# Optimization experiments

Hardware: AMD Instinct MI355X
Metric: run time of the kernel (lower is better)

## Reference

```python
import math
import jax
import jax.numpy as jnp
from jax import lax
import numpy as np

D_MODEL = 1024
BATCH = 4
SEQ = 8192
DEPTH = 2

GRID_W = 64
CTX_LEN = 256
MLA_HEADS = 8
MLA_Q_RANK = 256
MLA_KV_RANK = 128
MLA_NOPE = 64
MLA_ROPE = 32
MLA_V = 64
MLA_QK = MLA_NOPE + MLA_ROPE
MLA_W = MLA_HEADS * MLA_V
SWA_HEADS = 8
SWA_KV_HEADS = 2
SWA_DIM = 64
SWA_W = SWA_HEADS * SWA_DIM
WINDOW = 128
DIFF_HEADS = 4
DIFF_DIM = 64
DIFF_W = DIFF_HEADS * 2 * DIFF_DIM
D_FF = 4 * D_MODEL
N_MOD = 6
Q_BLOCK = 128
ROPE_BASE = 10000.0
EPS = 1e-6
NEG_INF = -1e30
MLA_SCALE = MLA_QK ** -0.5
SWA_SCALE = SWA_DIM ** -0.5
DIFF_SCALE = DIFF_DIM ** -0.5
IN_SPLITS = (MLA_Q_RANK, MLA_KV_RANK, MLA_ROPE,
             SWA_HEADS * SWA_DIM, SWA_KV_HEADS * SWA_DIM, SWA_KV_HEADS * SWA_DIM,
             DIFF_W, DIFF_W, DIFF_W,
             D_MODEL, D_MODEL, D_MODEL)
IN_COLS = sum(IN_SPLITS)


def rms_norm(x, g):
    xf = x.astype(jnp.float32)
    y = xf * lax.rsqrt(jnp.mean(xf * xf, axis=-1, keepdims=True) + EPS)
    return (y * g.astype(jnp.float32)).astype(x.dtype)


def modulate(x, shift, scale):
    return x * (1.0 + scale) + shift


def axial_rope_tables(n_tokens, rot_dim):
    rows = n_tokens // GRID_W
    row = jnp.repeat(jnp.arange(rows), GRID_W).astype(jnp.float32)
    col = jnp.tile(jnp.arange(GRID_W), rows).astype(jnp.float32)
    half = rot_dim // 2
    freqs = ROPE_BASE ** (-jnp.arange(0, half, 2, dtype=jnp.float32) / half)
    ar = row[:, None] * freqs
    ac = col[:, None] * freqs
    return (jnp.cos(ar), jnp.sin(ar), jnp.cos(ac), jnp.sin(ac))


def _rotate_half(x, cos, sin):
    n = x.shape[-1] // 2
    x1, x2 = x[..., :n], x[..., n:]
    cos = cos[:, None, :].astype(x.dtype)
    sin = sin[:, None, :].astype(x.dtype)
    return jnp.concatenate([x1 * cos - x2 * sin, x2 * cos + x1 * sin], axis=-1)


def axial_rope(x, tab):
    cr, sr, cc, sc = tab
    half = x.shape[-1] // 2
    return jnp.concatenate([_rotate_half(x[..., :half], cr, sr),
                            _rotate_half(x[..., half:], cc, sc)], axis=-1)


def split_columns(proj):
    cuts = np.cumsum(IN_SPLITS)[:-1].tolist()
    return jnp.split(proj, cuts, axis=-1)


def prep_stream(proj, rope_mla, rope_hd, g_q_lora, w_uq, g_kv_lora, w_ukv,
                g_mla_q, g_mla_k, g_swa_q, g_swa_k, g_diff_q, g_diff_k):
    B, L = proj.shape[:2]
    q_lat, kv_lat, k_pe, sq, sk, sv, dq, dk, dv, ga, gb, gc = split_columns(proj)
    mq = (rms_norm(q_lat, g_q_lora) @ w_uq).reshape(B, L, MLA_HEADS, MLA_QK)
    kv = (rms_norm(kv_lat, g_kv_lora) @ w_ukv).reshape(B, L, MLA_HEADS, MLA_NOPE + MLA_V)
    k_pe = jnp.broadcast_to(k_pe[:, :, None, :], (B, L, MLA_HEADS, MLA_ROPE))
    mk = jnp.concatenate([kv[..., :MLA_NOPE], k_pe], axis=-1)
    mv = kv[..., MLA_NOPE:]
    mq = rms_norm(mq, g_mla_q)
    mk = rms_norm(mk, g_mla_k)
    sq = rms_norm(sq.reshape(B, L, SWA_HEADS, SWA_DIM), g_swa_q)
    sk = rms_norm(sk.reshape(B, L, SWA_KV_HEADS, SWA_DIM), g_swa_k)
    sv = sv.reshape(B, L, SWA_KV_HEADS, SWA_DIM)
    dq = rms_norm(dq.reshape(B, L, 2 * DIFF_HEADS, DIFF_DIM), g_diff_q)
    dk = rms_norm(dk.reshape(B, L, 2 * DIFF_HEADS, DIFF_DIM), g_diff_k)
    dv = dv.reshape(B, L, DIFF_HEADS, 2 * DIFF_DIM)
    if rope_mla is not None:
        mq = jnp.concatenate([mq[..., :MLA_NOPE], axial_rope(mq[..., MLA_NOPE:], rope_mla)], axis=-1)
        mk = jnp.concatenate([mk[..., :MLA_NOPE], axial_rope(mk[..., MLA_NOPE:], rope_mla)], axis=-1)
        sq = axial_rope(sq, rope_hd)
        sk = axial_rope(sk, rope_hd)
        dq = axial_rope(dq, rope_hd)
        dk = axial_rope(dk, rope_hd)
    dq = dq.reshape(B, L, DIFF_HEADS, 2, DIFF_DIM)
    dk = dk.reshape(B, L, DIFF_HEADS, 2, DIFF_DIM)
    return {"mla": (mq, mk, mv), "swa": (sq, sk, sv),
            "diff": (dq[..., 0, :], dq[..., 1, :], dk[..., 0, :], dk[..., 1, :], dv),
            "gates": (ga, gb, gc)}


def sweep_query_blocks(fn, qs):
    B, L = qs[0].shape[:2]
    nb = L // Q_BLOCK
    blocks = tuple(jnp.swapaxes(q.reshape((B, nb, Q_BLOCK) + q.shape[2:]), 0, 1) for q in qs)
    out = lax.map(lambda a: fn(a[0], a[1]), (blocks, jnp.arange(nb)))
    return jnp.swapaxes(out, 0, 1).reshape((B, L) + out.shape[3:])


def mla_attend(q, k, v):
    s = jnp.einsum('bqhd,bkhd->bhqk', q, k).astype(jnp.float32) * MLA_SCALE
    p = jax.nn.softmax(s, axis=-1)
    return jnp.einsum('bhqk,bkhd->bqhd', p.astype(v.dtype), v)


def diff_attend(q1, q2, k1, k2, v, lam):
    s1 = jnp.einsum('bqhd,bkhd->bhqk', q1, k1).astype(jnp.float32) * DIFF_SCALE
    s2 = jnp.einsum('bqhd,bkhd->bhqk', q2, k2).astype(jnp.float32) * DIFF_SCALE
    p = jax.nn.softmax(s1, axis=-1) - lam * jax.nn.softmax(s2, axis=-1)
    return jnp.einsum('bhqk,bkhd->bqhd', p.astype(v.dtype), v)


def gqa_sink_attend(q, k, v, sink, valid):
    B, Lq, H, d = q.shape
    kvh = k.shape[2]
    G = H // kvh
    qg = q.reshape(B, Lq, kvh, G, d)
    s = jnp.einsum('bqkgd,bjkd->bkgqj', qg, k).astype(jnp.float32) * SWA_SCALE
    if valid is not None:
        s = jnp.where(valid, s, NEG_INF)
    sink_col = jnp.broadcast_to(sink.astype(jnp.float32).reshape(kvh, G)[None, :, :, None, None],
                                s.shape[:-1] + (1,))
    p = jax.nn.softmax(jnp.concatenate([s, sink_col], axis=-1), axis=-1)[..., :-1]
    o = jnp.einsum('bkgqj,bjkd->bqkgd', p.astype(v.dtype), v)
    return o.reshape(B, Lq, H, d)


def latent_mixers(lat, ctp, sink, lam):
    mq, mk, mv = lat["mla"]
    _, cmk, cmv = ctp["mla"]
    mk_all = jnp.concatenate([cmk, mk], axis=1)
    mv_all = jnp.concatenate([cmv, mv], axis=1)
    y_mla = sweep_query_blocks(lambda qb, b: mla_attend(qb[0], mk_all, mv_all), (mq,))
    sq, sk, sv = lat["swa"]
    _, csk, csv = ctp["swa"]
    L = sq.shape[1]
    n_ctx = csk.shape[1]
    pad = ((0, 0), (Q_BLOCK, Q_BLOCK), (0, 0), (0, 0))
    kp = jnp.pad(sk, pad)
    vp = jnp.pad(sv, pad)

    def swa_block(qb, b):
        start = b * Q_BLOCK
        kw = lax.dynamic_slice_in_dim(kp, start, 3 * Q_BLOCK, axis=1)
        vw = lax.dynamic_slice_in_dim(vp, start, 3 * Q_BLOCK, axis=1)
        qpos = start + jnp.arange(Q_BLOCK)
        kpos = start - Q_BLOCK + jnp.arange(3 * Q_BLOCK)
        win = (jnp.abs(qpos[:, None] - kpos[None, :]) <= WINDOW) & (kpos[None, :] >= 0) & (kpos[None, :] < L)
        valid = jnp.concatenate([jnp.ones((Q_BLOCK, n_ctx), dtype=bool), win], axis=1)
        return gqa_sink_attend(qb[0], jnp.concatenate([csk, kw], axis=1),
                               jnp.concatenate([csv, vw], axis=1), sink, valid)

    y_swa = sweep_query_blocks(swa_block, (sq,))
    q1, q2, k1, k2, dv = lat["diff"]
    _, _, ck1, ck2, cdv = ctp["diff"]
    k1_all = jnp.concatenate([ck1, k1], axis=1)
    k2_all = jnp.concatenate([ck2, k2], axis=1)
    dv_all = jnp.concatenate([cdv, dv], axis=1)
    y_diff = sweep_query_blocks(lambda qb, b: diff_attend(qb[0], qb[1], k1_all, k2_all, dv_all, lam), (q1, q2))
    return y_mla, y_swa, y_diff


def context_mixers(ctp, sink, lam):
    mq, mk, mv = ctp["mla"]
    sq, sk, sv = ctp["swa"]
    q1, q2, k1, k2, dv = ctp["diff"]
    return (mla_attend(mq, mk, mv), gqa_sink_attend(sq, sk, sv, sink, None),
            diff_attend(q1, q2, k1, k2, dv, lam))


def merge_branches(ys, gates, g_diff_sub, lam_init, w_up_mla, w_up_swa, w_up_diff, w_o):
    y_mla, y_swa, y_diff = ys
    ga, gb, gc = gates
    B, L = y_mla.shape[:2]
    y_diff = rms_norm(y_diff, g_diff_sub) * (1.0 - lam_init)
    m = (jax.nn.sigmoid(ga) * (y_mla.reshape(B, L, MLA_W) @ w_up_mla)
         + jax.nn.sigmoid(gb) * (y_swa.reshape(B, L, SWA_W) @ w_up_swa)
         + jax.nn.sigmoid(gc) * (y_diff.reshape(B, L, DIFF_W) @ w_up_diff))
    return m @ w_o


def sq_relu_mlp(h, w_in, w_out):
    return jnp.square(jax.nn.relu(h @ w_in)) @ w_out


def setup_inputs(seed: int = 0) -> dict:
    key = jax.random.key(seed)
    ks = jax.random.split(key, 31)
    f32 = jnp.float32

    def nrm(i, shape, scale):
        return jax.random.normal(ks[i], shape, f32) * scale

    def gain(i, shape):
        return 1.0 + 0.05 * jax.random.normal(ks[i], shape, f32)

    D = D_MODEL
    return {
        "x": nrm(0, (BATCH, SEQ, D), 1.0),
        "c": nrm(1, (BATCH, D), 1.0),
        "ctx": nrm(2, (BATCH, CTX_LEN, D), 1.0),
        "c_ctx": nrm(3, (D,), 1.0),
        "w_mod": nrm(4, (DEPTH, D, N_MOD * D), 0.5 * D ** -0.5),
        "b_mod": nrm(5, (DEPTH, N_MOD * D), 0.01),
        "g_norm_attn": gain(6, (DEPTH, D)),
        "g_norm_mlp": gain(7, (DEPTH, D)),
        "w_in": nrm(8, (DEPTH, D, IN_COLS), D ** -0.5),
        "g_q_lora": gain(9, (DEPTH, MLA_Q_RANK)),
        "w_uq": nrm(10, (DEPTH, MLA_Q_RANK, MLA_HEADS * MLA_QK), MLA_Q_RANK ** -0.5),
        "g_kv_lora": gain(11, (DEPTH, MLA_KV_RANK)),
        "w_ukv": nrm(12, (DEPTH, MLA_KV_RANK, MLA_HEADS * (MLA_NOPE + MLA_V)), MLA_KV_RANK ** -0.5),
        "g_mla_q": gain(13, (DEPTH, MLA_QK)),
        "g_mla_k": gain(14, (DEPTH, MLA_QK)),
        "w_up_mla": nrm(15, (DEPTH, MLA_W, D), MLA_W ** -0.5),
        "g_swa_q": gain(16, (DEPTH, SWA_DIM)),
        "g_swa_k": gain(17, (DEPTH, SWA_DIM)),
        "swa_sink": nrm(18, (DEPTH, SWA_HEADS), 0.5),
        "w_up_swa": nrm(19, (DEPTH, SWA_W, D), SWA_W ** -0.5),
        "g_diff_q": gain(20, (DEPTH, DIFF_DIM)),
        "g_diff_k": gain(21, (DEPTH, DIFF_DIM)),
        "lambda_q1": nrm(22, (DEPTH, DIFF_DIM), 0.1),
        "lambda_k1": nrm(23, (DEPTH, DIFF_DIM), 0.1),
        "lambda_q2": nrm(24, (DEPTH, DIFF_DIM), 0.1),
        "lambda_k2": nrm(25, (DEPTH, DIFF_DIM), 0.1),
        "g_diff_sub": gain(26, (DEPTH, 2 * DIFF_DIM)),
        "w_up_diff": nrm(27, (DEPTH, DIFF_W, D), DIFF_W ** -0.5),
        "w_o": nrm(28, (DEPTH, D, D), D ** -0.5),
        "w_mlp_in": nrm(29, (DEPTH, D, D_FF), D ** -0.5),
        "w_mlp_out": nrm(30, (DEPTH, D_FF, D), D_FF ** -0.5),
    }


def reference(x, c, ctx, c_ctx, w_mod, b_mod, g_norm_attn, g_norm_mlp, w_in,
# ... rest of the reference not shown
```

## Files before the change

### kernel.hip

```cpp
#include <hip/hip_runtime.h>
#include <hip/hip_cooperative_groups.h>
#include <cstdio>
#include <cstdint>
namespace cg = cooperative_groups;

typedef unsigned short bf16_t;
typedef short bf16x8 __attribute__((ext_vector_type(8)));
typedef short s16x4 __attribute__((ext_vector_type(4)));
typedef float f32x16 __attribute__((ext_vector_type(16)));
typedef float f32x4 __attribute__((ext_vector_type(4)));
typedef float f32x2 __attribute__((ext_vector_type(2)));
typedef __bf16 bf16x2_t __attribute__((ext_vector_type(2)));
typedef unsigned u32x2 __attribute__((ext_vector_type(2)));
typedef unsigned u32x4 __attribute__((ext_vector_type(4)));
#define LDS_AS __attribute__((address_space(3)))
#define DI __device__ __forceinline__

constexpr int D = 1024, NB = 4, SEQ = 8192, NCTX = 256;
constexpr int TL = NB * SEQ;
constexpr int TC = NB * NCTX;
constexpr int T = TL + TC;
constexpr int PN = 2720;
constexpr int C_QLAT = 0, C_KVLAT = 256, C_KPE = 384, C_SQ = 416, C_SK = 928, C_SV = 1056, C_DQ = 1184, C_DK = 1696, C_DV = 2208;
constexpr float EPS = 1e-6f;
// ... 273 lines not shown
    if (kt + 2 < nkt) issue(kt + 2, st >= 1 ? st - 1 : 2);
    LDS_AS unsigned char* sa = smem + st * GST;
#pragma unroll
    for (int s = 0; s < 4; ++s) {
      const int co = ((2 * s + h) ^ swz) << 4;
      const bf16x8 a0 = lds128(sa + arow + co), a1 = lds128(sa + arow + 32 * 128 + co);
      const bf16x8 b0 = lds128(sa + brow + co), b1 = lds128(sa + brow + 32 * 128 + co);
      acc[0][0] = MFMA32(b0, a0, acc[0][0]); acc[0][1] = MFMA32(b1, a0, acc[0][1]);
      acc[1][0] = MFMA32(b0, a1, acc[1][0]); acc[1][1] = MFMA32(b1, a1, acc[1][1]);
    }
    st = (st == 2) ? 0 : st + 1;
  }
}
DI void zero_acc(f32x16 (&acc)[2][2]) {
#pragma unroll
  for (int a = 0; a < 2; ++a)
#pragma unroll
    for (int b = 0; b < 2; ++b)
#pragma unroll
      for (int i = 0; i < 16; ++i) acc[a][b][i] = 0.f;
}
DI void tile_decode(int id, int NT, int& mt, int& nt) { const int per = 4 * NT, g = id / per, w = id % per; mt = g * 4 + (w & 3); nt = w >> 2; }

template <int ACT> DI void epi_store_bf16(const f32x16 (&acc)[2][2], bf16_t* dst, int ldc, int row0, int col0, int ncols) {
  const int tid_ = tidx(), lane = tid_ & 63, wave = tid_ >> 6, h = lane >> 5, wm = wave >> 1, wn = wave & 1;
#pragma unroll
  for (int bi = 0; bi < 2; ++bi)
#pragma unroll
    for (int bj = 0; bj < 2; ++bj)
#pragma unroll
      for (int g = 0; g < 4; ++g) {
        const int row = row0 + wm * 64 + bi * 32 + (lane & 31), col = col0 + wn * 64 + bj * 32 + 8 * g + 4 * h;
        float v[4];
#pragma unroll
        for (int j = 0; j < 4; ++j) { v[j] = acc[bi][bj][4 * g + j]; if (ACT == 1) { v[j] = fmaxf(v[j], 0.f); v[j] *= v[j]; } }
        if (col < ncols) { u32x2 w = {pk2(v[0], v[1]), pk2(v[2], v[3])}; *(u32x2*)(dst + (size_t)row * ldc + col) = w; }
      }
}
DI void epi_residual(const f32x16 (&acc)[2][2], const float* xin, float* xout, const float* gate, int row0, int col0) {
  const int tid_ = tidx(), lane = tid_ & 63, wave = tid_ >> 6, h = lane >> 5, wm = wave >> 1, wn = wave & 1;
#pragma unroll
  for (int bi = 0; bi < 2; ++bi)
#pragma unroll
    for (int bj = 0; bj < 2; ++bj)
#pragma unroll
      for (int g = 0; g < 4; ++g) {
        const int row = row0 + wm * 64 + bi * 32 + (lane & 31), col = col0 + wn * 64 + bj * 32 + 8 * g + 4 * h;
        const f32x4 xi = *(const f32x4*)(xin + (size_t)row * 1024 + col), gv = *(const f32x4*)(gate + col);
        f32x4 o;
#pragma unroll
        for (int j = 0; j < 4; ++j) o[j] = xi[j] + gv[j] * acc[bi][bj][4 * g + j];
        *(f32x4*)(xout + (size_t)row * 1024 + col) = o;
      }
}

DI void phase_gemm_in(const Params& p, int l, LDS_AS unsigned char* smem, int dry) {
  const bf16_t* W = p.WB + (size_t)l * W_LAYER + W_IN;
  const int NT = 22, ntiles = (T / 256) * NT;
  for (int i = blockIdx.x; i < ntiles; i += gridDim.x) {
    int mt, nt; tile_decode(xcd_remap(i, ntiles), NT, mt, nt);
    f32x16 acc[2][2]; zero_acc(acc);
    gemm_kloop(p.H + (size_t)mt * 256 * 1024, 1024, 64, W + (size_t)nt * 128 * 1024, 1024, 16, acc, smem);
    if (!dry) epi_store_bf16<0>(acc, p.PROJ, PN, mt * 256, nt * 128, PN);
  }
}
DI void phase_gemm_mla(const Params& p, int l, LDS_AS unsigned char* smem, int dry) {
  const bf16_t* WQ = p.WB + (size_t)l * W_LAYER + W_UQ; const bf16_t* WK = p.WB + (size_t)l * W_LAYER + W_UKV;
  const int NT = 14, ntiles = (T / 256) * NT;
  for (int i = blockIdx.x; i < ntiles; i += gridDim.x) {
    int mt, nt; tile_decode(xcd_remap(i, ntiles), NT, mt, nt);
    f32x16 acc[2][2]; zero_acc(acc);
    if (nt < 6) {
      gemm_kloop(p.PROJ + (size_t)mt * 256 * PN + C_QLAT, PN, 64, WQ + (size_t)nt * 128 * 256, 256, 4, acc, smem);
      if (!dry) epi_store_bf16<0>(acc, p.MQ, 768, mt * 256, nt * 128, 768);
    } else {
      gemm_kloop(p.PROJ + (size_t)mt * 256 * PN + C_KVLAT, PN, 64, WK + (size_t)(nt - 6) * 128 * 128, 128, 2, acc, smem);
      if (!dry) epi_store_bf16<0>(acc, p.KV, 1024, mt * 256, (nt - 6) * 128, 1024);
    }
  }
}
DI void phase_merge(const Params& p, int l, LDS_AS unsigned char* smem, int dry) {
  const bf16_t* WL = p.WB + (size_t)l * W_LAYER;
  const int NT = 8, MT = (l == 1) ? TL / 256 : T / 256, ntiles = MT * NT;
  bf16_t* M = p.KV;
  for (int i = blockIdx.x; i < ntiles; i += gridDim.x) {
    int mt, nt; tile_decode(xcd_remap(i, ntiles), NT, mt, nt);
    unsigned tp[2][2][8];
#pragma unroll
    for (int a = 0; a < 2; ++a)
#pragma unroll
      for (int b = 0; b < 2; ++b)
#pragma unroll
        for (int e = 0; e < 8; ++e) tp[a][b][e] = 0u;
#pragma unroll 1
    for (int br = 0; br < 3; ++br) {
      unsigned gp[2][2][8];
      {
        f32x16 ag[2][2]; zero_acc(ag);
        gemm_kloop(p.H + (size_t)mt * 256 * 1024, 1024, 64, WL + W_IN + (size_t)(2816 + br * 1024 + nt * 128) * 1024, 1024, 16, ag, smem);
#pragma unroll
// ... 1 lines not shown
#pragma unroll
          for (int b = 0; b < 2; ++b)
#pragma unroll
            for (int e = 0; e < 8; ++e)
              gp[a][b][e] = pk2(__builtin_amdgcn_rcpf(1.f + __builtin_amdgcn_exp2f(-LOG2E * ag[a][b][2 * e])),
                                __builtin_amdgcn_rcpf(1.f + __builtin_amdgcn_exp2f(-LOG2E * ag[a][b][2 * e + 1])));
      }
      f32x16 ay[2][2]; zero_acc(ay);
      const int lda = (br == 0) ? 768 : PN, kstep = (br == 0) ? 96 : 64;
      const size_t aofs = (br == 0) ? (size_t)T * PN : (size_t)(br == 1 ? C_SQ : C_DQ);
      __builtin_amdgcn_sched_barrier(0);
      gemm_kloop(p.PROJ + aofs + (size_t)mt * 256 * lda, lda, kstep, WL + W_UPM + (size_t)br * 1024 * 512 + (size_t)nt * 128 * 512, 512, 8, ay, smem);
#pragma unroll
      for (int a = 0; a < 2; ++a)
#pragma unroll
        for (int b = 0; b < 2; ++b)
#pragma unroll
          for (int e = 0; e < 8; ++e) {
            const float t0 = __uint_as_float(tp[a][b][e] << 16) + __uint_as_float(gp[a][b][e] << 16) * ay[a][b][2 * e];
            const float t1 = __uint_as_float(tp[a][b][e] & 0xffff0000u) + __uint_as_float(gp[a][b][e] & 0xffff0000u) * ay[a][b][2 * e + 1];
            tp[a][b][e] = pk2(t0, t1);
          }
    }
    {
      const int tid_ = tidx(), lane = tid_ & 63, wave = tid_ >> 6, h = lane >> 5, wm = wave >> 1, wn = wave & 1;
#pragma unroll
      for (int bi = 0; bi < 2; ++bi)
#pragma unroll
        for (int bj = 0; bj < 2; ++bj)
#pragma unroll
          for (int g = 0; g < 4; ++g) {
            const int row = mt * 256 + wm * 64 + bi * 32 + (lane & 31), col = nt * 128 + wn * 64 + bj * 32 + 8 * g + 4 * h;
            u32x2 w = {tp[bi][bj][2 * g], tp[bi][bj][2 * g + 1]};
            if (!dry) *(u32x2*)(M + (size_t)row * 1024 + col) = w;
          }
    }
  }
}
DI void phase_residual_gemm(const Params& p, int l, int which, LDS_AS unsigned char* smem, int dry) {
  const bf16_t* WL = p.WB + (size_t)l * W_LAYER;
  const int NT = 8, MT = (l == 1) ? TL / 256 : T / 256, ntiles = MT * NT;
  const bf16_t* Abase = which == 0 ? (const bf16_t*)opq(p.KV) : (const bf16_t*)opq(p.PROJ);
  const int K = which == 0 ? 1024 : 4096;
  const bf16_t* W = WL + (which == 0 ? W_O : W_M2);
  const bool first = (which == 0 && l == 0);
  const float* px = opq(p.x); const float* pctx = opq(p.ctx); float* pout = opq(p.out); float* pcx = opq(p.CX);
  const float* slat = first ? px : (const float*)pout; const float* sctx = first ? pctx : (const float*)pcx;
  for (int i = blockIdx.x; i < ntiles; i += gridDim.x) {
    int mt, nt; tile_decode(xcd_remap(i, ntiles), NT, mt, nt);
    f32x16 acc[2][2]; zero_acc(acc);
    gemm_kloop(Abase + (size_t)mt * 256 * K, K, 64, W + (size_t)nt * 128 * K, K, K / 64, acc, smem);
    const int row0 = mt * 256;
    const float* xin; float* xout; int bidx, r0;
    if (row0 < TL) { xin = slat; xout = pout; bidx = row0 >> 13; r0 = row0; }
    else { xin = sctx; xout = pcx; bidx = 4; r0 = row0 - TL; }
    const float* gate = p.modtab + (size_t)(l * 5 + bidx) * 6144 + (which == 0 ? 2048 : 5120);
    if (!dry) epi_residual(acc, xin, xout, gate, r0, nt * 128);
  }
}
DI void phase_mlp_in(const Params& p, int l, LDS_AS unsigned char* smem, int dry) {
  const bf16_t* W = p.WB + (size_t)l * W_LAYER + W_M1;
  const int NT = 32, MT = (l == 1) ? TL / 256 : T / 256, ntiles = MT * NT;
  bf16_t* U = p.PROJ;
  for (int i = blockIdx.x; i < ntiles; i += gridDim.x) {
    int mt, nt; tile_decode(xcd_remap(i, ntiles), NT, mt, nt);
    f32x16 acc[2][2]; zero_acc(acc);
    gemm_kloop(p.H + (size_t)mt * 256 * 1024, 1024, 64, W + (size_t)nt * 128 * 1024, 1024, 16, acc, smem);
    if (!dry) epi_store_bf16<1>(acc, U, 4096, mt * 256, nt * 128, 4096);
  }
}

DI void phase_prep_a(const Params& p, int l, int dry) {
  const int tid_ = tidx(), lane = tid_ & 63, wave = tid_ >> 6;
  const float gsq = p.g_swa_q[l * 64 + lane], gsk = p.g_swa_k[l * 64 + lane], gdq = p.g_diff_q[l * 64 + lane], gdk = p.g_diff_k[l * 64 + lane];
  const f32x4 gql = *(const f32x4*)(p.g_q_lora + l * 256 + lane * 4);
  const f32x2 gkl = *(const f32x2*)(p.g_kv_lora + l * 128 + lane * 2);
  const float freq = __builtin_amdgcn_exp2f(-(float)(lane & 15) * (13.287712379549449f / 16.f));
  const float sgn = ((lane >> 4) & 1) ? 1.f : -1.f;
  for (int row = blockIdx.x * 8 + wave; row < T; row += gridDim.x * 8) {
    bf16_t* base = p.PROJ + (size_t)row * PN;
    const bool islat = row < TL;
    float cs = 1.f, sn = 0.f;
    if (islat) {
      const int t = row & 8191; const float pos = (float)((lane >> 5) ? (t & 63) : (t >> 6));
      const float rev = (pos * freq) * 0.15915494309189535f;
      cs = __builtin_amdgcn_cosf(rev); sn = __builtin_amdgcn_sinf(rev);
    }
    {
      const u32x2 raw = *(const u32x2*)(base + C_QLAT + lane * 4);
      float v[4] = {__uint_as_float(raw[0] << 16), __uint_as_float(raw[0] & 0xffff0000u), __uint_as_float(raw[1] << 16), __uint_as_float(raw[1] & 0xffff0000u)};
      const float ss = wave_sum(v[0] * v[0] + v[1] * v[1] + v[2] * v[2] + v[3] * v[3]);
      const float rstd = rsqrtf(ss * (1.f / 256.f) + EPS);
      u32x2 w = {pk2(v[0] * rstd * gql[0], v[1] * rstd * gql[1]), pk2(v[2] * rstd * gql[2], v[3] * rstd * gql[3])};
      if (!dry) *(u32x2*)(base + C_QLAT + lane * 4) = w;
    }
    {
      const unsigned raw = *(const unsigned*)(base + C_KVLAT + lane * 2);
      const float v0 = __uint_as_float(raw << 16), v1 = __uint_as_float(raw & 0xffff0000u);
      const float ss = wave_sum(v0 * v0 + v1 * v1);
      const float rstd = rsqrtf(ss * (1.f / 128.f) + EPS);
      if (!dry) *(unsigned*)(base + C_KVLAT + lane * 2) = pk2(v0 * rstd * gkl[0], v1 * rstd * gkl[1]);
    }
#pragma unroll 2
    for (int vi = 0; vi < 26; ++vi) {
      int cb; float g, sc;
      if (vi < 8) { cb = C_SQ + vi * 64; g = gsq; sc = 0.125f * LOG2E; }
      else if (vi < 10) { cb = C_SK + (vi - 8) * 64; g = gsk; sc = 1.f; }
      else if (vi < 18) { cb = C_DQ + (vi - 10) * 64; g = gdq; sc = 0.125f * LOG2E; }
      else { cb = C_DK + (vi - 18) * 64; g = gdk; sc = 1.f; }
      const float xv = bf2f(base[cb + lane]);
      const float ss = wave_sum(xv * xv);
      float y = xv * rsqrtf(ss * (1.f / 64.f) + EPS) * g;
      const float pr = __shfl_xor(y, 16);
      y = (y * cs + sgn * pr * sn) * sc;
      if (!dry) base[cb + lane] = f2bf(y);
    }
  }
}
DI void phase_prep_c(const Params& p, int l, int dry) {
  const int tid_ = tidx(), lane = tid_ & 63, wave = tid_ >> 6, l32 = lane & 31;
  const float gq0 = p.g_mla_q[l * 96 + lane], gq1 = p.g_mla_q[l * 96 + 64 + l32], gk0 = p.g_mla_k[l * 96 + lane], gk1 = p.g_mla_k[l * 96 + 64 + l32];
  const float freq = __builtin_amdgcn_exp2f(-(float)(lane & 7) * (13.287712379549449f / 8.f));
  const float sgn = ((lane >> 3) & 1) ? 1.f : -1.f;
  const float qs = 0.10206207261596575f * LOG2E;
  for (int row = blockIdx.x * 8 + wave; row < T; row += gridDim.x * 8) {
    const bool islat = row < TL;
    float cs = 1.f, sn = 0.f;
    if (islat) {
      const int t = row & 8191; const float pos = (float)(((lane >> 4) & 1) ? (t & 63) : (t >> 6));
      const float rev = (pos * freq) * 0.15915494309189535f;
      cs = __builtin_amdgcn_cosf(rev); sn = __builtin_amdgcn_sinf(rev);
    }
    const float kpe = bf2f(p.PROJ[(size_t)row * PN + C_KPE + l32]);
    bf16_t* mq = p.MQ + (size_t)row * 768; const bf16_t* kv = p.KV + (size_t)row * 1024; bf16_t* km = p.KM + (size_t)row * 768;
#pragma unroll 2
    for (int hd = 0; hd < 8; ++hd) {
      {
        const float x0 = bf2f(mq[hd * 96 + lane]), x1 = bf2f(mq[hd * 96 + 64 + l32]);
        const float ss = wave_sum(x0 * x0 + (lane < 32 ? x1 * x1 : 0.f));
        const float rstd = rsqrtf(ss * (1.f / 96.f) + EPS);
        const float y0 = x0 * rstd * gq0; float y1 = x1 * rstd * gq1;
        const float pr = __shfl_xor(y1, 8);
        y1 = y1 * cs + sgn * pr * sn;
        if (!dry) { mq[hd * 96 + lane] = f2bf(y0 * qs); if (lane < 32) mq[hd * 96 + 64 + lane] = f2bf(y1 * qs); }
      }
      {
        const float x0 = bf2f(kv[hd * 128 + lane]), x1 = kpe;
        const float ss = wave_sum(x0 * x0 + (lane < 32 ? x1 * x1 : 0.f));
        const float rstd = rsqrtf(ss * (1.f / 96.f) + EPS);
        const float y0 = x0 * rstd * gk0; float y1 = x1 * rstd * gk1;
        const float pr = __shfl_xor(y1, 8);
        y1 = y1 * cs + sgn * pr * sn;
        if (!dry) { km[hd * 96 + lane] = f2bf(y0); if (lane < 32) km[hd * 96 + 64 + lane] = f2bf(y1); }
      }
    }
  }
}

struct AttnArgs {
  const bf16_t* q; int qpitch;
  const bf16_t* k; int kpitch;
  const bf16_t* v; int vpitch;
  bf16_t* o; int opitch;
  int krow_ctx, krow_lat;
  int nct, lt0, lt1;
  int qrow0, qpos0;
  float mb, sinkterm;
  float lam, osc; const float* gsub;
  int dry;
  bf16_t* o0;
};

template <int QSTEPS> DI void load_q(const AttnArgs& a, int colofs, bf16x8 (&qf)[QSTEPS]) {
  const int tid_ = tidx(), lane = tid_ & 63, wave = tid_ >> 6, h = lane >> 5, l32 = lane & 31;
  const bf16_t* qr = a.q + (size_t)(a.qrow0 + wave * 32 + l32) * a.qpitch + 8 * h + colofs;
#pragma unroll
// ... 34 lines not shown
  int vbase[NDB];
  {
    const int l16 = lane & 15, qq = l16 >> 2, pp = l16 & 3, g16 = (lane >> 4) & 1;
#pragma unroll
    for (int db = 0; db < NDB; ++db) {
      const int cl = 2 * g16 + (pp >> 1);
      const int c = (DV == 64) ? (4 * (db ^ (qq >> 1)) + cl) : (4 * (db ^ qq) + cl);
      vbase[db] = (4 * h + qq) * VP + c * 16 + (pp & 1) * 8;
    }
  }
  f32x16 O[NMAP][NDB];
#pragma unroll
  for (int m = 0; m < NMAP; ++m)
#pragma unroll
    for (int db = 0; db < NDB; ++db)
#pragma unroll
      for (int i = 0; i < 16; ++i) O[m][db][i] = 0.f;
  float lsum[NMAP];
#pragma unroll
  for (int m = 0; m < NMAP; ++m) lsum[m] = 0.f;
  const float negmb = -a.mb;
  const int qpos = a.qpos0 + wave * 32 + l32;

  asm volatile("s_waitcnt vmcnt(0)" ::: "memory");
  __syncthreads();
  issue(0, 0);
  if (ntile > 1) issue(1, 1);
  if (ntile > 2) issue(2, 2);
#pragma unroll 1
  for (int ti = 0; ti < ntile; ++ti) {
    const int rem = ntile - 1 - ti;
    if (rem >= 2) { if (NLD == 2) asm volatile("s_waitcnt vmcnt(4)" ::: "memory"); else asm volatile("s_waitcnt vmcnt(6)" ::: "memory"); }
    else if (rem == 1) { if (NLD == 2) asm volatile("s_waitcnt vmcnt(2)" ::: "memory"); else asm volatile("s_waitcnt vmcnt(3)" ::: "memory"); }
    else asm volatile("s_waitcnt vmcnt(0)" ::: "memory");
    __builtin_amdgcn_s_barrier();
    asm volatile("" ::: "memory");
    if (ti + 3 < ntile) issue(ti + 3, (ti + 3) & 3);
    __builtin_amdgcn_sched_barrier(0);
    LDS_AS unsigned char* st = smem + (ti & 3) * AST;
    LDS_AS unsigned char* sv = st + 8192;
#pragma unroll
    for (int m = 0; m < NMAP; ++m) {
      float ls = 0.f;
#pragma unroll
      for (int kb = 0; kb < 2; ++kb) {
        f32x16 S;
#pragma unroll
        for (int i = 0; i < 16; ++i) S[i] = (DV == 128) ? 0.f : negmb;
        LDS_AS unsigned char* ka = st + (NKA == 2 ? m * 8192 : 0) + kb * 32 * 128 + krowA;
#pragma unroll
        for (int s = 0; s < 4; ++s) S = MFMA32(lds128(ka + (((2 * s + h) ^ kswzA) << 4)), qfr[s], S);
        if (KB) {
          LDS_AS unsigned char* kbp = st + 16384 + kb * 32 * 64 + krowB;
#pragma unroll
          for (int s = 0; s < 2; ++s) S = MFMA32(lds128(kbp + (((2 * s + h) ^ kswzB) << 4)), qfr[4 + s], S);
        }
        if (WIN) {
          if (ti >= a.nct) {
            const int kp0 = (a.lt0 + ti - a.nct) * 64 + 4 * h - qpos + kb * 32;
#pragma unroll
            for (int i = 0; i < 16; ++i) {
              const int dlt = kp0 + (i & 3) + 8 * (i >> 2);
              if (dlt > 128 || dlt < -128) S[i] = -INFINITY;
            }
          }
        }
#pragma unroll
        for (int i = 0; i < 16; ++i) { S[i] = __builtin_amdgcn_exp2f((DV == 128) ? S[i] + negmb : S[i]); ls += S[i]; }
#pragma unroll
        for (int s = 0; s < 2; ++s) {
          u32x4 pw;
#pragma unroll
          for (int j = 0; j < 4; ++j) pw[j] = pk2(S[8 * s + 2 * j], S[8 * s + 2 * j + 1]);
          const bf16x8 pb = __builtin_bit_cast(bf16x8, pw);
          const int rc = (kb * 32 + 16 * s) * VP;
#pragma unroll
          for (int db = 0; db < NDB; ++db) {
            const s16x4 lo = __builtin_amdgcn_ds_read_tr16_b64_v4i16((LDS_AS s16x4*)(sv + vbase[db] + rc));
            const s16x4 hi = __builtin_amdgcn_ds_read_tr16_b64_v4i16((LDS_AS s16x4*)(sv + vbase[db] + rc + 8 * VP));
            const bf16x8 vf = __builtin_shufflevector(lo, hi, 0, 1, 2, 3, 4, 5, 6, 7);
            O[m][db] = MFMA32(vf, pb, O[m][db]);
          }
        }
        __builtin_amdgcn_sched_barrier(0);
      }
      lsum[m] += ls;
    }
  }
  const float lt = lsum[0] + __shfl_xor(lsum[0], 32) + a.sinkterm;
  const float inv = 1.f / lt;
  bf16_t* orow = a.o + (size_t)(a.qrow0 + wave * 32 + l32) * a.opitch + 4 * h;
  if (a.dry) return;
  if (EPI == 0) {
#pragma unroll
    for (int db = 0; db < NDB; ++db)
#pragma unroll
      for (int g = 0; g < 4; ++g) {
        u32x2 w = {pk2(O[0][db][4 * g] * inv, O[0][db][4 * g + 1] * inv), pk2(O[0][db][4 * g + 2] * inv, O[0][db][4 * g + 3] * inv)};
        *(u32x2*)(orow + db * 32 + 8 * g) = w;
      }
  } else {
    const float c1 = inv * a.lam;
    float ss = 0.f;
#pragma unroll
    for (int db = 0; db < NDB; ++db)
#pragma unroll
      for (int g = 0; g < 4; ++g) {
        const u32x2 raw = *(const u32x2*)(a.o0 + (size_t)(a.qrow0 + wave * 32 + l32) * 512 + 4 * h + db * 32 + 8 * g);
        const float o0[4] = {__uint_as_float(raw[0] << 16), __uint_as_float(raw[0] & 0xffff0000u), __uint_as_float(raw[1] << 16), __uint_as_float(raw[1] & 0xffff0000u)};
// ... 180 lines not shown
```

Before: 8.967 ms.

## Stage GEMM epilogues through LDS, vectorize prep phases, reschedule attention inner loop

GEMM epilogues now stage accumulator tiles in LDS and write wider coalesced 16-byte rows instead of scattered 8-byte stores. The prep phases (RMSNorm plus RoPE) are rewritten to load vectorised 4-element chunks for two rows at once, using sub-wave shuffles instead of full-wave reductions. The attention inner loop is split into K read, QK, softmax and PV steps with explicit sched barriers so LDS reads overlap MFMA work. This costs extra LDS traffic and syncthreads in epilogues, and the attention loop now assumes a single map (NMAP indexing dropped).

```diff
diff --git a/kernel.hip b/kernel.hip
--- a/kernel.hip
+++ b/kernel.hip
@@ -319,36 +319,51 @@
 }
 DI void tile_decode(int id, int NT, int& mt, int& nt) { const int per = 4 * NT, g = id / per, w = id % per; mt = g * 4 + (w & 3); nt = w >> 2; }
 
-template <int ACT> DI void epi_store_bf16(const f32x16 (&acc)[2][2], bf16_t* dst, int ldc, int row0, int col0, int ncols) {
-  const int tid_ = tidx(), lane = tid_ & 63, wave = tid_ >> 6, h = lane >> 5, wm = wave >> 1, wn = wave & 1;
+constexpr int EPW = 17408;
+template <int ACT> DI LDS_AS unsigned char* stage_tile(const f32x16 (&acc)[2][2], LDS_AS unsigned char* smem) {
+  const int tid_ = tidx(), lane = tid_ & 63, wave = tid_ >> 6, h = lane >> 5;
+  __syncthreads();
+  LDS_AS unsigned char* reg = smem + wave * EPW;
 #pragma unroll
   for (int bi = 0; bi < 2; ++bi)
 #pragma unroll
     for (int bj = 0; bj < 2; ++bj)
 #pragma unroll
       for (int g = 0; g < 4; ++g) {
-        const int row = row0 + wm * 64 + bi * 32 + (lane & 31), col = col0 + wn * 64 + bj * 32 + 8 * g + 4 * h;
-        float v[4];
+        f32x4 v;
 #pragma unroll
         for (int j = 0; j < 4; ++j) { v[j] = acc[bi][bj][4 * g + j]; if (ACT == 1) { v[j] = fmaxf(v[j], 0.f); v[j] *= v[j]; } }
-        if (col < ncols) { u32x2 w = {pk2(v[0], v[1]), pk2(v[2], v[3])}; *(u32x2*)(dst + (size_t)row * ldc + col) = w; }
-      }
-}
-DI void epi_residual(const f32x16 (&acc)[2][2], const float* xin, float* xout, const float* gate, int row0, int col0) {
-  const int tid_ = tidx(), lane = tid_ & 63, wave = tid_ >> 6, h = lane >> 5, wm = wave >> 1, wn = wave & 1;
-#pragma unroll
-  for (int bi = 0; bi < 2; ++bi)
-#pragma unroll
-    for (int bj = 0; bj < 2; ++bj)
-#pragma unroll
-      for (int g = 0; g < 4; ++g) {
-        const int row = row0 + wm * 64 + bi * 32 + (lane & 31), col = col0 + wn * 64 + bj * 32 + 8 * g + 4 * h;
-        const f32x4 xi = *(const f32x4*)(xin + (size_t)row * 1024 + col), gv = *(const f32x4*)(gate + col);
-        f32x4 o;
-#pragma unroll
-        for (int j = 0; j < 4; ++j) o[j] = xi[j] + gv[j] * acc[bi][bj][4 * g + j];
-        *(f32x4*)(xout + (size_t)row * 1024 + col) = o;
-      }
+        *(LDS_AS f32x4*)(reg + (bi * 32 + (lane & 31)) * 272 + (bj * 32 + 8 * g + 4 * h) * 4) = v;
+      }
+  return reg;
+}
+template <int ACT> DI void epi_store_bf16(const f32x16 (&acc)[2][2], bf16_t* dst, int ldc, int row0, int col0, int ncols, LDS_AS unsigned char* smem) {
+  LDS_AS unsigned char* reg = stage_tile<ACT>(acc, smem);
+  const int tid_ = tidx(), lane = tid_ & 63, wave = tid_ >> 6, wm = wave >> 1, wn = wave & 1;
+  const int c = (lane & 7) * 8, col = col0 + wn * 64 + c;
+#pragma unroll
+  for (int i = 0; i < 8; ++i) {
+    const int r = i * 8 + (lane >> 3);
+    const f32x4 a = *(LDS_AS f32x4*)(reg + r * 272 + c * 4), b = *(LDS_AS f32x4*)(reg + r * 272 + c * 4 + 16);
+    u32x4 w = {pk2(a[0], a[1]), pk2(a[2], a[3]), pk2(b[0], b[1]), pk2(b[2], b[3])};
+    if (col < ncols) *(u32x4*)(dst + (size_t)(row0 + wm * 64 + r) * ldc + col) = w;
+  }
+}
+DI void epi_residual(const f32x16 (&acc)[2][2], const float* xin, float* xout, const float* gate, int row0, int col0, LDS_AS unsigned char* smem) {
+  LDS_AS unsigned char* reg = stage_tile<0>(acc, smem);
+  const int tid_ = tidx(), lane = tid_ & 63, wave = tid_ >> 6, wm = wave >> 1, wn = wave & 1;
+  const int c = (lane & 15) * 4, col = col0 + wn * 64 + c;
+  const f32x4 gv = *(const f32x4*)(gate + col);
+#pragma unroll
+  for (int i = 0; i < 16; ++i) {
+    const int r = i * 4 + (lane >> 4);
+    const size_t off = (size_t)(row0 + wm * 64 + r) * 1024 + col;
+    const f32x4 a = *(LDS_AS f32x4*)(reg + r * 272 + c * 4), xi = *(const f32x4*)(xin + off);
+    f32x4 o;
+#pragma unroll
+    for (int j = 0; j < 4; ++j) o[j] = xi[j] + gv[j] * a[j];
+    *(f32x4*)(xout + off) = o;
+  }
 }
 
 DI void phase_gemm_in(const Params& p, int l, LDS_AS unsigned char* smem, int dry) {
@@ -358,7 +373,7 @@
     int mt, nt; tile_decode(xcd_remap(i, ntiles), NT, mt, nt);
     f32x16 acc[2][2]; zero_acc(acc);
     gemm_kloop(p.H + (size_t)mt * 256 * 1024, 1024, 64, W + (size_t)nt * 128 * 1024, 1024, 16, acc, smem);
-    if (!dry) epi_store_bf16<0>(acc, p.PROJ, PN, mt * 256, nt * 128, PN);
+    if (!dry) epi_store_bf16<0>(acc, p.PROJ, PN, mt * 256, nt * 128, PN, smem);
   }
 }
 DI void phase_gemm_mla(const Params& p, int l, LDS_AS unsigned char* smem, int dry) {
@@ -369,10 +384,10 @@
     f32x16 acc[2][2]; zero_acc(acc);
     if (nt < 6) {
       gemm_kloop(p.PROJ + (size_t)mt * 256 * PN + C_QLAT, PN, 64, WQ + (size_t)nt * 128 * 256, 256, 4, acc, smem);
-      if (!dry) epi_store_bf16<0>(acc, p.MQ, 768, mt * 256, nt * 128, 768);
+      if (!dry) epi_store_bf16<0>(acc, p.MQ, 768, mt * 256, nt * 128, 768, smem);
     } else {
       gemm_kloop(p.PROJ + (size_t)mt * 256 * PN + C_KVLAT, PN, 64, WK + (size_t)(nt - 6) * 128 * 128, 128, 2, acc, smem);
-      if (!dry) epi_store_bf16<0>(acc, p.KV, 1024, mt * 256, (nt - 6) * 128, 1024);
+      if (!dry) epi_store_bf16<0>(acc, p.KV, 1024, mt * 256, (nt - 6) * 128, 1024, smem);
     }
   }
 }
@@ -420,18 +435,15 @@
             tp[a][b][e] = pk2(t0, t1);
           }
     }
-    {
-      const int tid_ = tidx(), lane = tid_ & 63, wave = tid_ >> 6, h = lane >> 5, wm = wave >> 1, wn = wave & 1;
-#pragma unroll
-      for (int bi = 0; bi < 2; ++bi)
-#pragma unroll
-        for (int bj = 0; bj < 2; ++bj)
-#pragma unroll
-          for (int g = 0; g < 4; ++g) {
-            const int row = mt * 256 + wm * 64 + bi * 32 + (lane & 31), col = nt * 128 + wn * 64 + bj * 32 + 8 * g + 4 * h;
-            u32x2 w = {tp[bi][bj][2 * g], tp[bi][bj][2 * g + 1]};
-            if (!dry) *(u32x2*)(M + (size_t)row * 1024 + col) = w;
-          }
+    if (!dry) {
+      f32x16 tot[2][2];
+#pragma unroll
+      for (int a = 0; a < 2; ++a)
+#pragma unroll
+        for (int b = 0; b < 2; ++b)
+#pragma unroll
+          for (int e = 0; e < 8; ++e) { tot[a][b][2 * e] = __uint_as_float(tp[a][b][e] << 16); tot[a][b][2 * e + 1] = __uint_as_float(tp[a][b][e] & 0xffff0000u); }
+      epi_store_bf16<0>(tot, M, 1024, mt * 256, nt * 128, 1024, smem);
     }
   }
 }
@@ -453,7 +465,7 @@
     if (row0 < TL) { xin = slat; xout = pout; bidx = row0 >> 13; r0 = row0; }
     else { xin = sctx; xout = pcx; bidx = 4; r0 = row0 - TL; }
     const float* gate = p.modtab + (size_t)(l * 5 + bidx) * 6144 + (which == 0 ? 2048 : 5120);
-    if (!dry) epi_residual(acc, xin, xout, gate, r0, nt * 128);
+    if (!dry) epi_residual(acc, xin, xout, gate, r0, nt * 128, smem);
   }
 }
 DI void phase_mlp_in(const Params& p, int l, LDS_AS unsigned char* smem, int dry) {
@@ -464,92 +476,152 @@
     int mt, nt; tile_decode(xcd_remap(i, ntiles), NT, mt, nt);
     f32x16 acc[2][2]; zero_acc(acc);
     gemm_kloop(p.H + (size_t)mt * 256 * 1024, 1024, 64, W + (size_t)nt * 128 * 1024, 1024, 16, acc, smem);
-    if (!dry) epi_store_bf16<1>(acc, U, 4096, mt * 256, nt * 128, 4096);
-  }
-}
-
+    if (!dry) epi_store_bf16<1>(acc, U, 4096, mt * 256, nt * 128, 4096, smem);
+  }
+}
+
+DI unsigned ld_u32(const bf16_t* p) { return *(const unsigned*)p; }
+DI void unpack4(u32x2 raw, float (&v)[4]) {
+  v[0] = __uint_as_float(raw[0] << 16); v[1] = __uint_as_float(raw[0] & 0xffff0000u); v[2] = __uint_as_float(raw[1] << 16); v[3] = __uint_as_float(raw[1] & 0xffff0000u);
+}
 DI void phase_prep_a(const Params& p, int l, int dry) {
-  const int tid_ = tidx(), lane = tid_ & 63, wave = tid_ >> 6;
-  const float gsq = p.g_swa_q[l * 64 + lane], gsk = p.g_swa_k[l * 64 + lane], gdq = p.g_diff_q[l * 64 + lane], gdk = p.g_diff_k[l * 64 + lane];
+  const int tid_ = tidx(), lane = tid_ & 63, wave = tid_ >> 6, vsel = lane >> 4, j16 = lane & 15;
+  const f32x4 gsq = *(const f32x4*)(p.g_swa_q + l * 64 + 4 * j16), gsk = *(const f32x4*)(p.g_swa_k + l * 64 + 4 * j16);
+  const f32x4 gdq = *(const f32x4*)(p.g_diff_q + l * 64 + 4 * j16), gdk = *(const f32x4*)(p.g_diff_k + l * 64 + 4 * j16);
   const f32x4 gql = *(const f32x4*)(p.g_q_lora + l * 256 + lane * 4);
   const f32x2 gkl = *(const f32x2*)(p.g_kv_lora + l * 128 + lane * 2);
-  const float freq = __builtin_amdgcn_exp2f(-(float)(lane & 15) * (13.287712379549449f / 16.f));
-  const float sgn = ((lane >> 4) & 1) ? 1.f : -1.f;
-  for (int row = blockIdx.x * 8 + wave; row < T; row += gridDim.x * 8) {
-    bf16_t* base = p.PROJ + (size_t)row * PN;
-    const bool islat = row < TL;
-    float cs = 1.f, sn = 0.f;
-    if (islat) {
-      const int t = row & 8191; const float pos = (float)((lane >> 5) ? (t & 63) : (t >> 6));
-      const float rev = (pos * freq) * 0.15915494309189535f;
-      cs = __builtin_amdgcn_cosf(rev); sn = __builtin_amdgcn_sinf(rev);
-    }
-    {
-      const u32x2 raw = *(const u32x2*)(base + C_QLAT + lane * 4);
-      float v[4] = {__uint_as_float(raw[0] << 16), __uint_as_float(raw[0] & 0xffff0000u), __uint_as_float(raw[1] << 16), __uint_as_float(raw[1] & 0xffff0000u)};
-      const float ss = wave_sum(v[0] * v[0] + v[1] * v[1] + v[2] * v[2] + v[3] * v[3]);
-      const float rstd = rsqrtf(ss * (1.f / 256.f) + EPS);
-      u32x2 w = {pk2(v[0] * rstd * gql[0], v[1] * rstd * gql[1]), pk2(v[2] * rstd * gql[2], v[3] * rstd * gql[3])};
-      if (!dry) *(u32x2*)(base + C_QLAT + lane * 4) = w;
-    }
-    {
-      const unsigned raw = *(const unsigned*)(base + C_KVLAT + lane * 2);
-      const float v0 = __uint_as_float(raw << 16), v1 = __uint_as_float(raw & 0xffff0000u);
-      const float ss = wave_sum(v0 * v0 + v1 * v1);
-      const float rstd = rsqrtf(ss * (1.f / 128.f) + EPS);
-      if (!dry) *(unsigned*)(base + C_KVLAT + lane * 2) = pk2(v0 * rstd * gkl[0], v1 * rstd * gkl[1]);
-    }
-#pragma unroll 2
-    for (int vi = 0; vi < 26; ++vi) {
-      int cb; float g, sc;
-      if (vi < 8) { cb = C_SQ + vi * 64; g = gsq; sc = 0.125f * LOG2E; }
-      else if (vi < 10) { cb = C_SK + (vi - 8) * 64; g = gsk; sc = 1.f; }
-      else if (vi < 18) { cb = C_DQ + (vi - 10) * 64; g = gdq; sc = 0.125f * LOG2E; }
-      else { cb = C_DK + (vi - 18) * 64; g = gdk; sc = 1.f; }
-      const float xv = bf2f(base[cb + lane]);
-      const float ss = wave_sum(xv * xv);
-      float y = xv * rsqrtf(ss * (1.f / 64.f) + EPS) * g;
-      const float pr = __shfl_xor(y, 16);
-      y = (y * cs + sgn * pr * sn) * sc;
-      if (!dry) base[cb + lane] = f2bf(y);
+  float freq[4];
+#pragma unroll
+  for (int jj = 0; jj < 4; ++jj) freq[jj] = __builtin_amdgcn_exp2f(-(float)(4 * (j16 & 3) + jj) * (13.287712379549449f / 16.f)) * 0.15915494309189535f;
+  const float sgn = ((j16 >> 2) & 1) ? 1.f : -1.f;
+  const int stride = gridDim.x * 8;
+  for (int row0 = blockIdx.x * 8 + wave; row0 < T; row0 += 2 * stride) {
+    u32x2 rq[2], rv[2][7]; unsigned rk[2];
+#pragma unroll
+    for (int t = 0; t < 2; ++t) {
+      const int row = (row0 + t * stride < T) ? row0 + t * stride : row0;
+      const bf16_t* base = p.PROJ + (size_t)row * PN;
+      rq[t] = *(const u32x2*)(base + C_QLAT + lane * 4);
+      rk[t] = ld_u32(base + C_KVLAT + lane * 2);
+#pragma unroll
+      for (int it = 0; it < 7; ++it) rv[t][it] = *(const u32x2*)(base + C_SQ + 64 * (4 * it + vsel) + 4 * j16);
+    }
+#pragma unroll
+    for (int t = 0; t < 2; ++t) {
+      const int row = row0 + t * stride;
+      if (row >= T) break;
+      bf16_t* base = p.PROJ + (size_t)row * PN;
+      const bool islat = row < TL;
+      float cs[4], sn[4];
+      if (islat) {
+        const int tt = row & 8191; const float pos = (float)((j16 >> 3) ? (tt & 63) : (tt >> 6));
+#pragma unroll
+        for (int jj = 0; jj < 4; ++jj) { const float rev = pos * freq[jj]; cs[jj] = __builtin_amdgcn_cosf(rev); sn[jj] = __builtin_amdgcn_sinf(rev); }
+      } else {
+#pragma unroll
+        for (int jj = 0; jj < 4; ++jj) { cs[jj] = 1.f; sn[jj] = 0.f; }
+      }
+      {
+        float v[4]; unpack4(rq[t], v);
+        const float ss = wave_sum(v[0] * v[0] + v[1] * v[1] + v[2] * v[2] + v[3] * v[3]);
+        const float rstd = rsqrtf(ss * (1.f / 256.f) + EPS);
+        u32x2 w = {pk2(v[0] * rstd * gql[0], v[1] * rstd * gql[1]), pk2(v[2] * rstd * gql[2], v[3] * rstd * gql[3])};
+        if (!dry) *(u32x2*)(base + C_QLAT + lane * 4) = w;
+      }
+      {
+        const float v0 = __uint_as_float(rk[t] << 16), v1 = __uint_as_float(rk[t] & 0xffff0000u);
+        const float ss = wave_sum(v0 * v0 + v1 * v1);
+        const float rstd = rsqrtf(ss * (1.f / 128.f) + EPS);
+        if (!dry) *(unsigned*)(base + C_KVLAT + lane * 2) = pk2(v0 * rstd * gkl[0], v1 * rstd * gkl[1]);
+      }
+#pragma unroll
+      for (int it = 0; it < 7; ++it) {
+        const f32x4 g = (it < 2) ? gsq : (it == 2 ? gsk : (it < 5 ? gdq : gdk));
+        const float sc = (it < 2 || it == 3 || it == 4) ? 0.125f * LOG2E : 1.f;
+        float v[4]; unpack4(rv[t][it], v);
+        float ss = v[0] * v[0] + v[1] * v[1] + v[2] * v[2] + v[3] * v[3];
+        ss += __shfl_xor(ss, 8); ss += __shfl_xor(ss, 4); ss += __shfl_xor(ss, 2); ss += __shfl_xor(ss, 1);
+        const float rstd = rsqrtf(ss * (1.f / 64.f) + EPS);
+        float y[4];
+#pragma unroll
+        for (int jj = 0; jj < 4; ++jj) {
+          const float yy = v[jj] * rstd * g[jj];
+          const float pr = __shfl_xor(yy, 4);
+          y[jj] = (yy * cs[jj] + sgn * pr * sn[jj]) * sc;
+        }
+        u32x2 w = {pk2(y[0], y[1]), pk2(y[2], y[3])};
+        if (!dry && (it != 2 || vsel < 2)) *(u32x2*)(base + C_SQ + 64 * (4 * it + vsel) + 4 * j16) = w;
+      }
     }
   }
 }
 DI void phase_prep_c(const Params& p, int l, int dry) {
-  const int tid_ = tidx(), lane = tid_ & 63, wave = tid_ >> 6, l32 = lane & 31;
-  const float gq0 = p.g_mla_q[l * 96 + lane], gq1 = p.g_mla_q[l * 96 + 64 + l32], gk0 = p.g_mla_k[l * 96 + lane], gk1 = p.g_mla_k[l * 96 + 64 + l32];
-  const float freq = __builtin_amdgcn_exp2f(-(float)(lane & 7) * (13.287712379549449f / 8.f));
-  const float sgn = ((lane >> 3) & 1) ? 1.f : -1.f;
+  const int tid_ = tidx(), lane = tid_ & 63, wave = tid_ >> 6, hd = lane >> 3, sub = lane & 7;
+  f32x4 gq[3], gk[3];
+#pragma unroll
+  for (int i = 0; i < 3; ++i) { gq[i] = *(const f32x4*)(p.g_mla_q + l * 96 + 32 * i + 4 * sub); gk[i] = *(const f32x4*)(p.g_mla_k + l * 96 + 32 * i + 4 * sub); }
+  float freq[4];
+#pragma unroll
+  for (int jj = 0; jj < 4; ++jj) freq[jj] = __builtin_amdgcn_exp2f(-(float)(4 * (sub & 1) + jj) * (13.287712379549449f / 8.f)) * 0.15915494309189535f;
+  const float sgn = ((sub >> 1) & 1) ? 1.f : -1.f;
   const float qs = 0.10206207261596575f * LOG2E;
-  for (int row = blockIdx.x * 8 + wave; row < T; row += gridDim.x * 8) {
-    const bool islat = row < TL;
-    float cs = 1.f, sn = 0.f;
-    if (islat) {
-      const int t = row & 8191; const float pos = (float)(((lane >> 4) & 1) ? (t & 63) : (t >> 6));
-      const float rev = (pos * freq) * 0.15915494309189535f;
-      cs = __builtin_amdgcn_cosf(rev); sn = __builtin_amdgcn_sinf(rev);
-    }
-    const float kpe = bf2f(p.PROJ[(size_t)row * PN + C_KPE + l32]);
-    bf16_t* mq = p.MQ + (size_t)row * 768; const bf16_t* kv = p.KV + (size_t)row * 1024; bf16_t* km = p.KM + (size_t)row * 768;
-#pragma unroll 2
-    for (int hd = 0; hd < 8; ++hd) {
-      {
-        const float x0 = bf2f(mq[hd * 96 + lane]), x1 = bf2f(mq[hd * 96 + 64 + l32]);
-        const float ss = wave_sum(x0 * x0 + (lane < 32 ? x1 * x1 : 0.f));
+  const int stride = gridDim.x * 8;
+  for (int row0 = blockIdx.x * 8 + wave; row0 < T; row0 += 2 * stride) {
+    u32x2 rq[2][3], rkv[2][2], rpe[2];
+#pragma unroll
+    for (int t = 0; t < 2; ++t) {
+      const int row = (row0 + t * stride < T) ? row0 + t * stride : row0;
+#pragma unroll
+      for (int i = 0; i < 3; ++i) rq[t][i] = *(const u32x2*)(p.MQ + (size_t)row * 768 + hd * 96 + 32 * i + 4 * sub);
+#pragma unroll
+      for (int i = 0; i < 2; ++i) rkv[t][i] = *(const u32x2*)(p.KV + (size_t)row * 1024 + hd * 128 + 32 * i + 4 * sub);
+      rpe[t] = *(const u32x2*)(p.PROJ + (size_t)row * PN + C_KPE + 4 * sub);
+    }
+#pragma unroll
+    for (int t = 0; t < 2; ++t) {
+      const int row = row0 + t * stride;
+      if (row >= T) break;
+      const bool islat = row < TL;
+      float cs[4], sn[4];
+      if (islat) {
+        const int tt = row & 8191; const float pos = (float)((sub >> 2) ? (tt & 63) : (tt >> 6));
+#pragma unroll
+        for (int jj = 0; jj < 4; ++jj) { const float rev = pos * freq[jj]; cs[jj] = __builtin_amdgcn_cosf(rev); sn[jj] = __builtin_amdgcn_sinf(rev); }
+      } else {
+#pragma unroll
+        for (int jj = 0; jj < 4; ++jj) { cs[jj] = 1.f; sn[jj] = 0.f; }
+      }
+#pragma unroll
+      for (int qk = 0; qk < 2; ++qk) {
+        float v[3][4];
+        if (qk == 0) { unpack4(rq[t][0], v[0]); unpack4(rq[t][1], v[1]); unpack4(rq[t][2], v[2]); }
+        else { unpack4(rkv[t][0], v[0]); unpack4(rkv[t][1], v[1]); unpack4(rpe[t], v[2]); }
+        float ss = 0.f;
+#pragma unroll
+        for (int i = 0; i < 3; ++i)
+#pragma unroll
+          for (int jj = 0; jj < 4; ++jj) ss += v[i][jj] * v[i][jj];
+        ss += __shfl_xor(ss, 4); ss += __shfl_xor(ss, 2); ss += __shfl_xor(ss, 1);
         const float rstd = rsqrtf(ss * (1.f / 96.f) + EPS);
-        const float y0 = x0 * rstd * gq0; float y1 = x1 * rstd * gq1;
-        const float pr = __shfl_xor(y1, 8);
-        y1 = y1 * cs + sgn * pr * sn;
-        if (!dry) { mq[hd * 96 + lane] = f2bf(y0 * qs); if (lane < 32) mq[hd * 96 + 64 + lane] = f2bf(y1 * qs); }
-      }
-      {
-        const float x0 = bf2f(kv[hd * 128 + lane]), x1 = kpe;
-        const float ss = wave_sum(x0 * x0 + (lane < 32 ? x1 * x1 : 0.f));
-        const float rstd = rsqrtf(ss * (1.f / 96.f) + EPS);
-        const float y0 = x0 * rstd * gk0; float y1 = x1 * rstd * gk1;
-        const float pr = __shfl_xor(y1, 8);
-        y1 = y1 * cs + sgn * pr * sn;
-        if (!dry) { km[hd * 96 + lane] = f2bf(y0); if (lane < 32) km[hd * 96 + 64 + lane] = f2bf(y1); }
+        const float osc = (qk == 0) ? qs : 1.f;
+        u32x2 w[3];
+#pragma unroll
+        for (int i = 0; i < 3; ++i) {
+          float y[4];
+#pragma unroll
+          for (int jj = 0; jj < 4; ++jj) {
+            const float gg = (qk == 0) ? gq[i][jj] : gk[i][jj];
+            float yy = v[i][jj] * rstd * gg;
+            if (i == 2) { const float pr = __shfl_xor(yy, 2); yy = yy * cs[jj] + sgn * pr * sn[jj]; }
+            y[jj] = yy * osc;
+          }
+          w[i][0] = pk2(y[0], y[1]); w[i][1] = pk2(y[2], y[3]);
+        }
+        bf16_t* dst = (qk == 0 ? p.MQ : p.KM) + (size_t)row * 768 + hd * 96 + 4 * sub;
+        if (!dry) {
+#pragma unroll
+          for (int i = 0; i < 3; ++i) *(u32x2*)(dst + 32 * i) = w[i];
+        }
       }
     }
   }
@@ -630,6 +702,8 @@
   const float negmb = -a.mb;
   const int qpos = a.qpos0 + wave * 32 + l32;
 
+#pragma unroll
+  for (int s = 0; s < QSTEPS; ++s) asm volatile("" ::"v"(qfr[s]));
   asm volatile("s_waitcnt vmcnt(0)" ::: "memory");
   __syncthreads();
   issue(0, 0);
@@ -647,52 +721,83 @@
     __builtin_amdgcn_sched_barrier(0);
     LDS_AS unsigned char* st = smem + (ti & 3) * AST;
     LDS_AS unsigned char* sv = st + 8192;
-#pragma unroll
-    for (int m = 0; m < NMAP; ++m) {
-      float ls = 0.f;
-#pragma unroll
-      for (int kb = 0; kb < 2; ++kb) {
-        f32x16 S;
-#pragma unroll
-        for (int i = 0; i < 16; ++i) S[i] = (DV == 128) ? 0.f : negmb;
-        LDS_AS unsigned char* ka = st + (NKA == 2 ? m * 8192 : 0) + kb * 32 * 128 + krowA;
-#pragma unroll
-        for (int s = 0; s < 4; ++s) S = MFMA32(lds128(ka + (((2 * s + h) ^ kswzA) << 4)), qfr[s], S);
-        if (KB) {
-          LDS_AS unsigned char* kbp = st + 16384 + kb * 32 * 64 + krowB;
-#pragma unroll
-          for (int s = 0; s < 2; ++s) S = MFMA32(lds128(kbp + (((2 * s + h) ^ kswzB) << 4)), qfr[4 + s], S);
+    auto readK = [&](int kb, bf16x8 (&kf)[QSTEPS]) {
+      LDS_AS unsigned char* ka = st + kb * 32 * 128 + krowA;
+#pragma unroll
+      for (int s = 0; s < 4; ++s) kf[s] = lds128(ka + (((2 * s + h) ^ kswzA) << 4));
+      if (KB) {
+        LDS_AS unsigned char* kbp = st + 16384 + kb * 32 * 64 + krowB;
+#pragma unroll
+        for (int s = 0; s < 2; ++s) kf[4 + s] = lds128(kbp + (((2 * s + h) ^ kswzB) << 4));
+      }
+    };
+    auto readV = [&](int kb, bf16x8 (&vf)[2][NDB]) {
+#pragma unroll
+      for (int s = 0; s < 2; ++s)
+#pragma unroll
+        for (int db = 0; db < NDB; ++db) {
+          const int rc = (kb * 32 + 16 * s) * VP;
+          const s16x4 lo = __builtin_amdgcn_ds_read_tr16_b64_v4i16((LDS_AS s16x4*)(sv + vbase[db] + rc));
+          const s16x4 hi = __builtin_amdgcn_ds_read_tr16_b64_v4i16((LDS_AS s16x4*)(sv + vbase[db] + rc + 8 * VP));
+          vf[s][db] = __builtin_shufflevector(lo, hi, 0, 1, 2, 3, 4, 5, 6, 7);
         }
-        if (WIN) {
-          if (ti >= a.nct) {
-            const int kp0 = (a.lt0 + ti - a.nct) * 64 + 4 * h - qpos + kb * 32;
-#pragma unroll
-            for (int i = 0; i < 16; ++i) {
-              const int dlt = kp0 + (i & 3) + 8 * (i >> 2);
-              if (dlt > 128 || dlt < -128) S[i] = -INFINITY;
-            }
+    };
+    auto qk = [&](const bf16x8 (&kf)[QSTEPS], f32x16& S) {
+#pragma unroll
+      for (int i = 0; i < 16; ++i) S[i] = (DV == 128) ? 0.f : negmb;
+#pragma unroll
+      for (int s = 0; s < QSTEPS; ++s) S = MFMA32(kf[s], qfr[s], S);
+    };
+    auto softmax = [&](int kb, f32x16& S, bf16x8 (&pb)[2]) {
+      if (WIN) {
+        if (ti >= a.nct) {
+          const int kp0 = (a.lt0 + ti - a.nct) * 64 + 4 * h - qpos + kb * 32;
+#pragma unroll
+          for (int i = 0; i < 16; ++i) {
+            const int dlt = kp0 + (i & 3) + 8 * (i >> 2);
+            if (dlt > 128 || dlt < -128) S[i] = -INFINITY;
           }
         }
-#pragma unroll
-        for (int i = 0; i < 16; ++i) { S[i] = __builtin_amdgcn_exp2f((DV == 128) ? S[i] + negmb : S[i]); ls += S[i]; }
-#pragma unroll
-        for (int s = 0; s < 2; ++s) {
-          u32x4 pw;
-#pragma unroll
-          for (int j = 0; j < 4; ++j) pw[j] = pk2(S[8 * s + 2 * j], S[8 * s + 2 * j + 1]);
-          const bf16x8 pb = __builtin_bit_cast(bf16x8, pw);
-          const int rc = (kb * 32 + 16 * s) * VP;
-#pragma unroll
-          for (int db = 0; db < NDB; ++db) {
-            const s16x4 lo = __builtin_amdgcn_ds_read_tr16_b64_v4i16((LDS_AS s16x4*)(sv + vbase[db] + rc));
-            const s16x4 hi = __builtin_amdgcn_ds_read_tr16_b64_v4i16((LDS_AS s16x4*)(sv + vbase[db] + rc + 8 * VP));
-            const bf16x8 vf = __builtin_shufflevector(lo, hi, 0, 1, 2, 3, 4, 5, 6, 7);
-            O[m][db] = MFMA32(vf, pb, O[m][db]);
-          }
-        }
-        __builtin_amdgcn_sched_barrier(0);
-      }
-      lsum[m] += ls;
+      }
+      float ls = 0.f;
+#pragma unroll
+      for (int i = 0; i < 16; ++i) { S[i] = __builtin_amdgcn_exp2f((DV == 128) ? S[i] + negmb : S[i]); ls += S[i]; }
+      lsum[0] += ls;
+#pragma unroll
+      for (int s = 0; s < 2; ++s) {
+        u32x4 pw;
+#pragma unroll
+        for (int j = 0; j < 4; ++j) pw[j] = pk2(S[8 * s + 2 * j], S[8 * s + 2 * j + 1]);
+        pb[s] = __builtin_bit_cast(bf16x8, pw);
+      }
+    };
+    auto pv = [&](const bf16x8 (&vf)[2][NDB], const bf16x8 (&pb)[2]) {
+#pragma unroll
+      for (int s = 0; s < 2; ++s)
+#pragma unroll
+        for (int db = 0; db < NDB; ++db) O[0][db] = MFMA32(vf[s][db], pb[s], O[0][db]);
+    };
+    {
+      bf16x8 kf0[QSTEPS], kf1[QSTEPS], vf0[2][NDB], vf1[2][NDB], p0[2], p1[2];
+      f32x16 S0, S1;
+      readK(0, kf0); readV(0, vf0);
+      __builtin_amdgcn_sched_barrier(0);
+      qk(kf0, S0);
+      __builtin_amdgcn_sched_barrier(0);
+      readK(1, kf1);
+      __builtin_amdgcn_sched_barrier(0);
+      qk(kf1, S1);
+      __builtin_amdgcn_sched_barrier(0);
+      softmax(0, S0, p0);
+      __builtin_amdgcn_sched_barrier(0);
+      pv(vf0, p0);
+      __builtin_amdgcn_sched_barrier(0);
+      readV(1, vf1);
+      __builtin_amdgcn_sched_barrier(0);
+      softmax(1, S1, p1);
+      __builtin_amdgcn_sched_barrier(0);
+      pv(vf1, p1);
+      __builtin_amdgcn_sched_barrier(0);
     }
   }
   const float lt = lsum[0] + __shfl_xor(lsum[0], 32) + a.sinkterm;
```

Result: faster. 7.599 ms (-15.3%).
